# Kernel optimization log

Measured on AMD Instinct MI355X. Metric: run time of the kernel, lower is better.

The kernel has to match this reference:

```python
import math
import jax, jax.numpy as jnp
from jax import lax

D_MODEL = 1024
BATCH = 8
SEQ = 2048
DEPTH = 1
DEC_BATCH = 16
DEC_SEQ = 32
PAST_LEN = 2048

CHUNK = 64
Q_BLOCK = 128
DA_HEADS = 8
DA_HD = 64
DA_V = 2 * DA_HD
LRU_W = D_MODEL
LRU_BLOCKS = 8
LRU_BW = LRU_W // LRU_BLOCKS
CONV_W = 4
LRU_C = 8.0
XA_HEADS = 4
XA_HD = 256
N_MEM = 256
N_BUCKETS = 32
MAX_DISTANCE = 128
D_FF = ((8 * D_MODEL + 3 * 256 - 1) // (3 * 256)) * 256
N_BRANCH = 3
EPS = 1e-6
DA_QK_W = DA_HEADS * 2 * DA_HD
DA_V_W = DA_HEADS * DA_V
XA_W = XA_HEADS * XA_HD
IN_SPLITS = (DA_QK_W, 2 * DA_QK_W, 2 * DA_QK_W + DA_V_W, 2 * DA_QK_W + DA_V_W + LRU_W, 2 * DA_QK_W + DA_V_W + 2 * LRU_W)
IN_W = 2 * DA_QK_W + DA_V_W + 2 * LRU_W + XA_W


def rms_norm(x, g):
    x32 = x.astype(jnp.float32)
    y = x32 * lax.rsqrt(jnp.mean(x32 * x32, axis=-1, keepdims=True) + EPS)
    return (y * g.astype(jnp.float32)).astype(x.dtype)


def rel_bucket(rel):
    half = N_BUCKETS // 2
    max_exact = half // 2
    n = jnp.abs(rel)
    nf = jnp.maximum(n, 1).astype(jnp.float32)
    large = max_exact + (jnp.log(nf / max_exact) / math.log(MAX_DISTANCE / max_exact) * (half - max_exact)).astype(jnp.int32)
    large = jnp.minimum(large, half - 1)
    return jnp.where(rel > 0, half, 0) + jnp.where(n < max_exact, n, large)


def rel_bias(q_pos, k_pos, rel_table):
    b = rel_bucket(k_pos[None, :] - q_pos[:, None])
    return jnp.moveaxis(rel_table[b], -1, 0).astype(jnp.float32)


def diff_attention(q, k, v, q_pos, k_pos, rel_table, lam, subln_g, lambda_init):
    logits = jnp.einsum("bqhcd,bkhcd->bhcqk", q, k).astype(jnp.float32) * (DA_HD ** -0.5)
    logits = logits + rel_bias(q_pos, k_pos, rel_table)[None, :, None]
    visible = (k_pos[None, :] // CHUNK) <= (q_pos[:, None] // CHUNK)
    logits = jnp.where(visible, logits, -1e30)
    p = jax.nn.softmax(logits, axis=-1)
    w = p[:, :, 0] - lam * p[:, :, 1]
    out = jnp.einsum("bhqk,bkhe->bqhe", w.astype(v.dtype), v)
    return rms_norm(out, subln_g) * (1.0 - lambda_init)


def blocked_queries(attend, q, q_pos):
    B, S = q.shape[:2]
    nb = S // Q_BLOCK
    qb = jnp.moveaxis(q.reshape((B, nb, Q_BLOCK) + q.shape[2:]), 1, 0)
    pb = q_pos.reshape(nb, Q_BLOCK)
    out = lax.map(lambda a: attend(a[0], a[1]), (qb, pb))
    return jnp.moveaxis(out, 0, 1).reshape((B, S) + out.shape[3:])


def lru_combine(left, right):
    a_l, b_l = left
    a_r, b_r = right
    return a_l * a_r, a_r * b_l + b_r


def rglru_branch(xb, gb, conv_state, h0, conv_w, conv_b, w_rg_a, b_rg_a, w_rg_x, b_rg_x, rg_lambda):
    B, S, _ = xb.shape
    xpad = jnp.concatenate([conv_state.astype(xb.dtype), xb], axis=1)
    xc = conv_b + sum(xpad[:, j:j + S] * conv_w[j] for j in range(CONV_W))
    new_conv = xpad[:, -(CONV_W - 1):]
    xh = xc.reshape(B, S, LRU_BLOCKS, LRU_BW)
    r = jax.nn.sigmoid((jnp.einsum("bsni,nij->bsnj", xh, w_rg_a).reshape(B, S, LRU_W) + b_rg_a).astype(jnp.float32))
    i = jax.nn.sigmoid((jnp.einsum("bsni,nij->bsnj", xh, w_rg_x).reshape(B, S, LRU_W) + b_rg_x).astype(jnp.float32))
    log_a = -LRU_C * r * jax.nn.softplus(-rg_lambda.astype(jnp.float32))
    a = jnp.exp(log_a)
    mult = jnp.sqrt(-jnp.expm1(2.0 * log_a))
    u = mult * (i * xc.astype(jnp.float32))
    u = u.at[:, 0].add(a[:, 0] * h0.astype(jnp.float32))
    _, h = lax.associative_scan(lru_combine, (a, u), axis=1)
    out = h.astype(xb.dtype) * jax.nn.gelu(gb)
    return out, new_conv, h[:, -1]


def memory_kv(mem, g, w_mem_kv):
    B, M, _ = mem.shape
    kv = (rms_norm(mem, g) @ w_mem_kv).reshape(B, M, 2, XA_HEADS, XA_HD)
    return kv[:, :, 0], kv[:, :, 1]


def cross_attention(q, mem_k, mem_v):
    logits = jnp.einsum("bqhd,bmhd->bhqm", q, mem_k).astype(jnp.float32) * (XA_HD ** -0.5)
    p = jax.nn.softmax(logits, axis=-1)
    return jnp.einsum("bhqm,bmhd->bqhd", p.astype(mem_v.dtype), mem_v)


def layer_forward(x, pos, past_k, past_v, past_pos, conv_state, h0, mem_k, mem_v, rel_table, lp, lambda_init):
    B, S, _ = x.shape
    h = rms_norm(x, lp["norm_mix"])
    q, k, v, xb, gb, qc = jnp.split(h @ lp["w_in"], IN_SPLITS, axis=-1)
    q = q.reshape(B, S, DA_HEADS, 2, DA_HD)
    k = k.reshape(B, S, DA_HEADS, 2, DA_HD)
    v = v.reshape(B, S, DA_HEADS, DA_V)
    if past_k is None:
        k_all, v_all, k_pos = k, v, pos
    else:
        k_all = jnp.concatenate([past_k.astype(k.dtype), k], axis=1)
        v_all = jnp.concatenate([past_v.astype(v.dtype), v], axis=1)
        k_pos = jnp.concatenate([past_pos, pos])
    lam = (jnp.exp(jnp.sum(lp["lambda_q1"] * lp["lambda_k1"]).astype(jnp.float32))
           - jnp.exp(jnp.sum(lp["lambda_q2"] * lp["lambda_k2"]).astype(jnp.float32)) + lambda_init)

    def attend(qq, pp):
        return diff_attention(qq, k_all, v_all, pp, k_pos, rel_table, lam, lp["subln_g"], lambda_init)

    if S > Q_BLOCK:
        a_out = blocked_queries(attend, q, pos)
    else:
        a_out = attend(q, pos)
    if conv_state is None:
        conv_state = jnp.zeros((B, CONV_W - 1, LRU_W), xb.dtype)
        h0 = jnp.zeros((B, LRU_W), jnp.float32)
    b_out, new_conv, h_last = rglru_branch(xb, gb, conv_state, h0, lp["conv_w"], lp["conv_b"], lp["w_rg_a"],
                                           lp["b_rg_a"], lp["w_rg_x"], lp["b_rg_x"], lp["rg_lambda"])
    c_out = cross_attention(qc.reshape(B, S, XA_HEADS, XA_HD), mem_k.astype(x.dtype), mem_v.astype(x.dtype))
    ya = a_out.reshape(B, S, DA_V_W) @ lp["w_proj_a"]
    yb = b_out @ lp["w_proj_b"]
    yc = c_out.reshape(B, S, XA_W) @ lp["w_proj_c"]
    gates = jax.nn.sigmoid((h @ lp["w_gate"] + lp["b_gate"]).astype(jnp.float32)).astype(x.dtype)
    gates = gates.reshape(B, S, N_BRANCH, D_MODEL)
    merged = gates[:, :, 0] * ya + gates[:, :, 1] * yb + gates[:, :, 2] * yc
    x = x + merged @ lp["w_out"]
    h2 = rms_norm(x, lp["norm_ffn"])
    g_ff, u_ff = jnp.split(h2 @ lp["w_ffn_in"], 2, axis=-1)
    x = x + (jax.nn.silu(g_ff) * u_ff) @ lp["w_ffn_out"]
    return x, k, v, new_conv, h_last


def setup_inputs(seed: int = 0) -> dict:
    key = jax.random.key(seed)
    ks = jax.random.split(key, 40)
    f32 = jnp.float32
    nrm = lambda i, shape, s: jax.random.normal(ks[i], shape, f32) * s
    gain = lambda i, shape: 1.0 + 0.05 * jax.random.normal(ks[i], shape, f32)
    u = jax.random.uniform(ks[39], (DEPTH, LRU_W), f32, 0.9, 0.999)
    s = u ** (1.0 / LRU_C)
    return {
        "x_prompt": nrm(0, (BATCH, SEQ, D_MODEL), 1.0),
        "x_sample": nrm(1, (DEC_BATCH, DEC_SEQ, D_MODEL), 1.0),
        "mem_prompt": nrm(2, (BATCH, N_MEM, D_MODEL), 1.0),
        "cache_k": nrm(3, (DEPTH, DEC_BATCH, PAST_LEN, DA_HEADS, 2, DA_HD), 1.0),
        "cache_v": nrm(4, (DEPTH, DEC_BATCH, PAST_LEN, DA_HEADS, DA_V), 1.0),
        "state_conv": nrm(5, (DEPTH, DEC_BATCH, CONV_W - 1, LRU_W), 1.0),
        "state_lru": nrm(6, (DEPTH, DEC_BATCH, LRU_W), 0.5),
        "cache_mem_k": nrm(7, (DEPTH, DEC_BATCH, N_MEM, XA_HEADS, XA_HD), 1.0),
        "cache_mem_v": nrm(8, (DEPTH, DEC_BATCH, N_MEM, XA_HEADS, XA_HD), 1.0),
        "rel_table": nrm(9, (N_BUCKETS, DA_HEADS), 0.5),
        "norm_mix": gain(10, (DEPTH, D_MODEL)),
        "w_in": nrm(11, (DEPTH, D_MODEL, IN_W), D_MODEL ** -0.5),
        "lambda_q1": nrm(12, (DEPTH, DA_HD), 0.1),
        "lambda_k1": nrm(13, (DEPTH, DA_HD), 0.1),
        "lambda_q2": nrm(14, (DEPTH, DA_HD), 0.1),
        "lambda_k2": nrm(15, (DEPTH, DA_HD), 0.1),
        "subln_g": gain(16, (DEPTH, DA_V)),
        "conv_w": nrm(17, (DEPTH, CONV_W, LRU_W), CONV_W ** -0.5),
        "conv_b": nrm(18, (DEPTH, LRU_W), 0.01),
        "w_rg_a": nrm(19, (DEPTH, LRU_BLOCKS, LRU_BW, LRU_BW), LRU_BW ** -0.5),
        "b_rg_a": nrm(20, (DEPTH, LRU_W), 0.01),
        "w_rg_x": nrm(21, (DEPTH, LRU_BLOCKS, LRU_BW, LRU_BW), LRU_BW ** -0.5),
        "b_rg_x": nrm(22, (DEPTH, LRU_W), 0.01),
        "rg_lambda": jnp.log(s / (1.0 - s)),
        "norm_mem": gain(23, (DEPTH, D_MODEL)),
        "w_mem_kv": nrm(24, (DEPTH, D_MODEL, 2 * XA_W), D_MODEL ** -0.5),
        "w_proj_a": nrm(25, (DEPTH, DA_V_W, D_MODEL), DA_V_W ** -0.5),
        "w_proj_b": nrm(26, (DEPTH, LRU_W, D_MODEL), LRU_W ** -0.5),
        "w_proj_c": nrm(27, (DEPTH, XA_W, D_MODEL), XA_W ** -0.5),
        "w_gate": nrm(28, (DEPTH, D_MODEL, N_BRANCH * D_MODEL), D_MODEL ** -0.5),
        "b_gate": nrm(29, (DEPTH, N_BRANCH * D_MODEL), 0.01),
        "w_out": nrm(30, (DEPTH, D_MODEL, D_MODEL), D_MODEL ** -0.5),
        "norm_ffn": gain(31, (DEPTH, D_MODEL)),
        "w_ffn_in": nrm(32, (DEPTH, D_MODEL, 2 * D_FF), D_MODEL ** -0.5),
        "w_ffn_out": nrm(33, (DEPTH, D_FF, D_MODEL), D_FF ** -0.5),
        "norm_final": gain(34, (D_MODEL,)),
    }


def reference(x_prompt, x_sample, mem_prompt, cache_k, cache_v, state_conv, state_lru, cache_mem_k, cache_mem_v,
              rel_table, norm_mix, w_in, lambda_q1, lambda_k1, lambda_q2, lambda_k2, subln_g, conv_w, conv_b,
              w_rg_a, b_rg_a, w_rg_x, b_rg_x, rg_lambda, norm_mem, w_mem_kv, w_proj_a, w_proj_b, w_proj_c,
              w_gate, b_gate, w_out, norm_ffn, w_ffn_in, w_ffn_out, norm_final):
    past_len = cache_k.shape[2]
    pos_p = jnp.arange(x_prompt.shape[1], dtype=jnp.int32)
    past_pos = jnp.arange(past_len, dtype=jnp.int32)
    pos_s = past_len + jnp.arange(x_sample.shape[1], dtype=jnp.int32)
    xp, xs = x_prompt, x_sample
    kp_l, vp_l, cp_l, hp_l, mkp_l, mvp_l = [], [], [], [], [], []
    ks_l, vs_l, cs_l, hs_l = [], [], [], []
    for l in range(DEPTH):
        lambda_init = 0.8 - 0.6 * math.exp(-0.3 * l)
        lp = dict(norm_mix=norm_mix[l], w_in=w_in[l], lambda_q1=lambda_q1[l], lambda_k1=lambda_k1[l],
                  lambda_q2=lambda_q2[l], lambda_k2=lambda_k2[l], subln_g=subln_g[l], conv_w=conv_w[l],
                  conv_b=conv_b[l], w_rg_a=w_rg_a[l], b_rg_a=b_rg_a[l], w_rg_x=w_rg_x[l], b_rg_x=b_rg_x[l],
                  rg_lambda=rg_lambda[l], w_proj_a=w_proj_a[l], w_proj_b=w_proj_b[l], w_proj_c=w_proj_c[l],
                  w_gate=w_gate[l], b_gate=b_gate[l], w_out=w_out[l], norm_ffn=norm_ffn[l],
                  w_ffn_in=w_ffn_in[l], w_ffn_out=w_ffn_out[l])
        mk, mv = memory_kv(mem_prompt, norm_mem[l], w_mem_kv[l])
# ... rest of the reference not shown
```

## Files before the change

### kernel.hip

```cpp
#include <hip/hip_runtime.h>
#include <cstdio>
#include <cstdint>

#ifndef MK_N_LAUNCHES
#define MK_N_LAUNCHES 1
#endif

#define LAS __attribute__((address_space(3)))
#define GAS __attribute__((address_space(1)))
typedef unsigned short bf16_t;
typedef short bf16x8 __attribute__((ext_vector_type(8)));
typedef short s16x4 __attribute__((ext_vector_type(4)));
typedef float f32x2 __attribute__((ext_vector_type(2)));
typedef float f32x4 __attribute__((ext_vector_type(4)));
typedef float f32x16 __attribute__((ext_vector_type(16)));
typedef unsigned u32x2 __attribute__((ext_vector_type(2)));
typedef unsigned u32x4 __attribute__((ext_vector_type(4)));
typedef __bf16 bf16x2_t __attribute__((ext_vector_type(2)));

constexpr int DM = 1024, TP = 16384, TS = 512, TT = TP + TS, TMEM = 2048, TALL = TT + TMEM;
constexpr int SEQ = 2048, NBATCH = 8, DSEQ = 32, DBATCH = 16, PAST = 2048;
constexpr int INW = 6144, GATEW = 3072, DFF = 2816;
constexpr float EPS = 1e-6f;
constexpr float LOG2E = 1.4426950408889634f;
// ... 89 lines not shown
#define PG8_SCHED __builtin_amdgcn_sched_barrier(0)
#define PG8_ZERO() do { _Pragma("unroll") for (int a = 0; a < 2; ++a) _Pragma("unroll") for (int b = 0; b < 2; ++b) _Pragma("unroll") for (int m = 0; m < 4; ++m) _Pragma("unroll") for (int n = 0; n < 2; ++n) acc[a][b][m][n] = (f32x4){0.f, 0.f, 0.f, 0.f}; } while (0)
    Unit cur, nxt; int ui = 0;
    if (!S.next(0, cur)) return;
    f32x4 acc[2][2][4][2];
    PG8_ZERO();
    bf16x8 At[4][2], B0[2][2], B1[2][2];
    const char* cA = cur.A; const char* cB = cur.B;
    PG8_STAGE(PG8_SB(0, 0), cB, voffB); PG8_STAGE(PG8_SB(0, 1), cB + hstep, voffB); PG8_STAGE(PG8_SA(0, 0), cA, voffA); PG8_STAGE(PG8_SA(0, 1), cA + hstep, voffA);
    if (wr == 1) PG8_BAR;
    PG8_WAIT_V(2); PG8_BAR;
    PG8_STAGE(PG8_SB(1, 0), cB + kstep, voffB); PG8_STAGE(PG8_SA(1, 0), cA + kstep, voffA); PG8_STAGE(PG8_SB(1, 1), cB + hstep + kstep, voffB);
    PG8_WAIT_V(6); PG8_BAR;
    for (;;) {
        const bool has_next = S.next(ui + 1, nxt);
        const char* nA = has_next ? nxt.A : cA; const char* nB = has_next ? nxt.B : cB;
        for (int t = 0; t < nt; t += 2) {
            const bool last = (t == nt - 2);
            const char* a1 = cA + (size_t)(t + 1) * kstep;
            const char* a2 = last ? nA : cA + (size_t)(t + 2) * kstep; const char* b2 = last ? nB : cB + (size_t)(t + 2) * kstep;
            const char* a3 = a2 + kstep; const char* b3 = b2 + kstep;
            PG8_LDB(B0, 0, 0); PG8_LDB(B1, 0, 1); PG8_SCHED; PG8_LDA(At, 0, 0); PG8_STAGE(PG8_SA(1, 1), a1 + hstep, voffA);
            PG8_WAIT_V(8); PG8_WAIT_L(0); PG8_BAR; PG8_MMA(0, 0, At, B0); PG8_MMA(0, 1, At, B1); PG8_BAR; PG8_SCHED;
            PG8_LDA(At, 0, 1); PG8_STAGE(PG8_SB(0, 0), b2, voffB); PG8_STAGE(PG8_SB(0, 1), b2 + hstep, voffB); PG8_STAGE(PG8_SA(0, 0), a2, voffA);
            PG8_WAIT_V(8); PG8_WAIT_L(0); PG8_BAR; PG8_MMA(1, 0, At, B0); PG8_MMA(1, 1, At, B1); PG8_BAR; PG8_SCHED;
            PG8_LDB(B0, 1, 0); PG8_LDB(B1, 1, 1); PG8_SCHED; PG8_LDA(At, 1, 0); PG8_STAGE(PG8_SA(0, 1), a2 + hstep, voffA);
            PG8_WAIT_V(8); PG8_WAIT_L(0); PG8_BAR; PG8_MMA(0, 0, At, B0); PG8_MMA(0, 1, At, B1); PG8_BAR; PG8_SCHED;
            PG8_LDA(At, 1, 1); PG8_STAGE(PG8_SB(1, 0), b3, voffB); PG8_STAGE(PG8_SB(1, 1), b3 + hstep, voffB); PG8_STAGE(PG8_SA(1, 0), a3, voffA);
            PG8_WAIT_V(8); PG8_WAIT_L(0); PG8_BAR; PG8_MMA(1, 0, At, B0); PG8_MMA(1, 1, At, B1); PG8_BAR; PG8_SCHED;
        }
        if (wr == 0) PG8_BAR;
        const bool zero = E(acc, cur, wr, wc, fr, fq);
        if (!has_next) break;
        if (zero) PG8_ZERO();
        cur = nxt; cA = nA; cB = nB; ++ui;
        if (wr == 1) PG8_BAR;
    }
    PG8_WAIT_V(0);
    PG8_BAR;
#undef PG8_SA
#undef PG8_SB
#undef PG8_STAGE
#undef PG8_LDA
#undef PG8_LDB
#undef PG8_MMA
#undef PG8_WAIT_V
#undef PG8_WAIT_L
#undef PG8_BAR
#undef PG8_SCHED
#undef PG8_ZERO
}
}

#define TILE_FOR(...) \
    _Pragma("unroll") for (int ai = 0; ai < 2; ++ai) _Pragma("unroll") for (int m = 0; m < 4; ++m) { const int row = rowb + ai * 128 + m * 16; \
    _Pragma("unroll") for (int bj = 0; bj < 2; ++bj) { const int col = colb + bj * 128; f32x4& v0 = acc[ai][bj][m][0]; f32x4& v1 = acc[ai][bj][m][1]; __VA_ARGS__ } }

#define XB_TMO      128
#define XB_XCNT(j)  (256  + 64 * (j))
#define XB_XSUB(j)  (1280 + 64 * (j))
#define XB_XGEN(j)  (2304 + 64 * (j))
#define XB_TOP      3328
#define XB_TOPGEN   3392
#define XCD_BAR_WORDS 3456
#define XB_SPIN_CAP (1u << 18)
__device__ __forceinline__ unsigned xb_ld(unsigned* p)              { return __hip_atomic_load(p, __ATOMIC_RELAXED, __HIP_MEMORY_SCOPE_AGENT); }
__device__ __forceinline__ unsigned xb_add(unsigned* p, unsigned v) { return __hip_atomic_fetch_add(p, v, __ATOMIC_RELAXED, __HIP_MEMORY_SCOPE_AGENT); }
// ... 91 lines not shown
        if (r < I3) { transpose_item(a.in[I_WPA], 1024, 1024, (bf16_t*)(ws + WS_WP), r / 32, r % 32, 32 * (r % 32), nullptr, scr, lane); continue; } r -= I3;
        if (r < I3) { transpose_item(a.in[I_WPB], 1024, 1024, (bf16_t*)(ws + WS_WP), r / 32, r % 32, 1024 + 32 * (r % 32), nullptr, scr, lane); continue; } r -= I3;
        if (r < I3) { transpose_item(a.in[I_WPC], 1024, 1024, (bf16_t*)(ws + WS_WP), r / 32, r % 32, 2048 + 32 * (r % 32), nullptr, scr, lane); continue; } r -= I3;
        if (r < I3) { transpose_item(a.in[I_WOUT], 1024, 1024, (bf16_t*)(ws + WS_WO), r / 32, r % 32, 32 * (r % 32), nullptr, scr, lane); continue; } r -= I3;
        if (r < I7) { const int nb = r % 176, n0 = 32 * nb; const int ch0 = n0 < DFF ? n0 : n0 - DFF; const int dst = 256 * (ch0 / 128) + (n0 < DFF ? 0 : 128) + (ch0 % 128);
            transpose_item(a.in[I_WFI], 1024, 2 * DFF, (bf16_t*)(ws + WS_WFI), r / 176, nb, dst, a.in[I_NFFN], scr, lane); continue; } r -= I7;
        if (r < I8) { transpose_item(a.in[I_WFO], DFF, 1024, (bf16_t*)(ws + WS_WFO), r / 32, r % 32, 32 * (r % 32), nullptr, scr, lane); continue; } r -= I8;
        if (r < I9) { const int n = r / 8, s = r % 8;
          transpose_item(a.in[I_WRGA] + (size_t)n * 128 * 128, 128, 128, (bf16_t*)(ws + WS_WRG) + (size_t)n * 128 * 128, s / 4, s % 4, 32 * (s % 4), nullptr, scr, lane); continue; } r -= I9;
        { const int n = r / 8, s = r % 8;
          transpose_item(a.in[I_WRGX] + (size_t)n * 128 * 128, 128, 128, (bf16_t*)(ws + WS_WRG) + (size_t)(8 + n) * 128 * 128, s / 4, s % 4, 32 * (s % 4), nullptr, scr, lane); }
    }
    bf16_t* XN = (bf16_t*)(ws + WS_XN);
    for (int m = gw; m < TALL; m += NGW) {
        if (m < TP) norm_row_bf16(a.in[I_XP] + (size_t)m * DM, a.in[I_NMIX], XN + (size_t)m * DM, lane);
        else if (m < TT) norm_row_bf16(a.in[I_XS] + (size_t)(m - TP) * DM, a.in[I_NMIX], XN + (size_t)m * DM, lane);
        else norm_row_bf16(a.in[I_MEM] + (size_t)(m - TT) * DM, a.in[I_NMEM], XN + (size_t)m * DM, lane);
    }
}

struct Sched1 {
    const char* A; const char* B; int G, c;
    __device__ __forceinline__ bool next(int i, pg8::Unit& u) const {
        const int L = i * G + c;
        if (L < 66 * 36) { int pm, pn; pg8::tile_order(L, 66, 36, pm, pn); u.pm = pm; u.pn = pn; u.kind = pn >> 2;
            u.A = A + (size_t)pm * 256 * 1024 * 2; u.B = B + (size_t)pn * 256 * 1024 * 2; return true; }
        const int L2 = L - 66 * 36;
        if (L2 < 64) { int pm, pn; pg8::tile_order(L2, 8, 8, pm, pn); u.pm = pm; u.pn = pn; u.kind = 9;
            u.A = A + (size_t)(66 + pm) * 256 * 1024 * 2; u.B = B + (size_t)(36 + pn) * 256 * 1024 * 2; return true; }
        return false;
    }
};
struct Epi1 {
    bf16_t *Q, *Kb, *Vb, *XB, *GG, *QC, *G, *MK, *MV; float* out; const float* bgate;
    __device__ __forceinline__ bool operator()(f32x4 (&acc)[2][2][4][2], const pg8::Unit& u, int wr, int wc, int fr, int fq) const {
        const int rowb = u.pm * 256 + wr * 64 + fr, colb = (u.pn & 3) * 256 + wc * 32 + 8 * fq;
        const int kind = u.kind;
        if (kind == 0) { TILE_FOR( *(u32x4*)(Q + (size_t)row * DM + col) = pack8(v0 * QSCALE, v1 * QSCALE); ) }
        else if (kind == 1 || kind == 2) {
            bf16_t* B = kind == 1 ? Kb : Vb; const size_t op = kind == 1 ? O_KP : O_VP, os = kind == 1 ? O_KS : O_VS;
            TILE_FOR( *(u32x4*)(B + (size_t)row * DM + col) = pack8(v0, v1);
                      float* o = out + (row < TP ? op + (size_t)row * DM : os + (size_t)(row - TP) * DM) + col; *(f32x4*)o = v0; *(f32x4*)(o + 4) = v1; ) }
        else if (kind == 3) {
            TILE_FOR( *(u32x4*)(XB + (size_t)row * DM + col) = pack8(v0, v1);
                      if (row < TP) { const int s = row & (SEQ - 1); if (s >= SEQ - 3) { float* o = out + O_CP + (size_t)((row >> 11) * 3 + (s - (SEQ - 3))) * DM + col; *(f32x4*)o = v0; *(f32x4*)(o + 4) = v1; } }
                      else { const int rs = row - TP, s = rs & (DSEQ - 1); if (s >= DSEQ - 3) { float* o = out + O_CS + (size_t)((rs >> 5) * 3 + (s - (DSEQ - 3))) * DM + col; *(f32x4*)o = v0; *(f32x4*)(o + 4) = v1; } } ) }
        else if (kind == 4) {
            TILE_FOR( f32x4 g0, g1;
                      _Pragma("unroll") for (int j = 0; j < 4; ++j) { g0[j] = gelu_tanh(v0[j]); g1[j] = gelu_tanh(v1[j]); }
                      *(u32x4*)(GG + (size_t)row * DM + col) = pack8(g0, g1); ) }
        else if (kind == 5) { TILE_FOR( *(u32x4*)(QC + (size_t)row * DM + col) = pack8(v0 * CSCALE, v1 * CSCALE); ) }
        else if (kind <= 8) {
            const int gofs = (kind - 6) * 1024;
            TILE_FOR( const f32x4 b0 = *(const f32x4*)(bgate + gofs + col); const f32x4 b1 = *(const f32x4*)(bgate + gofs + col + 4); f32x4 g0, g1;
                      _Pragma("unroll") for (int j = 0; j < 4; ++j) { g0[j] = sigmoidf_(v0[j] + b0[j]); g1[j] = sigmoidf_(v1[j] + b1[j]); }
                      *(u32x4*)(G + (size_t)row * GATEW + gofs + col) = pack8(g0, g1); ) }
        else {
            bf16_t* B = u.pn < 4 ? MK : MV; const size_t ob = u.pn < 4 ? O_MKP : O_MVP;
            TILE_FOR( *(u32x4*)(B + (size_t)row * DM + col) = pack8(v0, v1);
                      float* o = out + ob + (size_t)row * DM + col; *(f32x4*)o = v0; *(f32x4*)(o + 4) = v1; ) }
        return true;
    }
};

struct Sched2 {
    const char* A0; const char* A1; const char* A2; const char* B; int G, c;
    __device__ __forceinline__ bool next(int i, pg8::Unit& u) const {
        const int j = i / 3, br = i - 3 * j; const int L = j * G + c;
        if (L >= 64 * 4) return false;
        int pm, pn; pg8::tile_order(L, 64, 4, pm, pn); u.pm = pm; u.pn = pn; u.kind = br;
        u.A = (br == 0 ? A0 : br == 1 ? A1 : A2) + (size_t)pm * 256 * 1024 * 2; u.B = B + (size_t)(br * 1024 + pn * 256) * 1024 * 2; return true;
    }
};
struct Epi2 {
    const bf16_t* G; bf16_t* MG; float* P;
    __device__ __forceinline__ bool operator()(f32x4 (&acc)[2][2][4][2], const pg8::Unit& u, int wr, int wc, int fr, int fq) const {
        const int rowb = u.pm * 256 + wr * 64 + fr, colb = u.pn * 256 + wc * 32 + 8 * fq;
        const int br = u.kind;
        TILE_FOR( const u32x4 gc = *(const u32x4*)(G + (size_t)row * GATEW + br * 1024 + col); float c[8]; unpack8(gc, c);
                  float* pp = P + (size_t)row * DM + col; f32x4 o0, o1;
                  _Pragma("unroll") for (int j = 0; j < 4; ++j) { o0[j] = v0[j] * c[j]; o1[j] = v1[j] * c[4 + j]; }
                  if (br > 0) { o0 += *(const f32x4*)pp; o1 += *(const f32x4*)(pp + 4); }
                  if (br < 2) { *(f32x4*)pp = o0; *(f32x4*)(pp + 4) = o1; }
                  else *(u32x4*)(MG + (size_t)row * DM + col) = pack8(o0, o1); )
        return true;
    }
};

struct SchedT {
    const char* A; const char* B; int nM, nN, K, G, c;
    __device__ __forceinline__ bool next(int i, pg8::Unit& u) const {
        const int L = i * G + c; if (L >= nM * nN) return false;
        int pm, pn; pg8::tile_order(L, nM, nN, pm, pn); u.pm = pm; u.pn = pn; u.kind = 0;
        u.A = A + (size_t)pm * 256 * K * 2; u.B = B + (size_t)pn * 256 * K * 2; return true;
    }
};
struct Epi3 {
    const float* xp; const float* xs; float* X1; bf16_t* X1B; float* SS;
    __device__ __forceinline__ bool operator()(f32x4 (&acc)[2][2][4][2], const pg8::Unit& u, int wr, int wc, int fr, int fq) const {
        const int rowb = u.pm * 256 + wr * 64 + fr, colb = u.pn * 256 + wc * 32 + 8 * fq;
#pragma unroll
        for (int ai = 0; ai < 2; ++ai)
#pragma unroll
            for (int m = 0; m < 4; ++m) { const int row = rowb + ai * 128 + m * 16; float ss = 0.f;
                const float* xr = row < TP ? xp + (size_t)row * DM : xs + (size_t)(row - TP) * DM;
#pragma unroll
                for (int bj = 0; bj < 2; ++bj) { const int col = colb + bj * 128;
                    const f32x4 a0 = acc[ai][bj][m][0] + *(const f32x4*)(xr + col), a1 = acc[ai][bj][m][1] + *(const f32x4*)(xr + col + 4);
                    *(f32x4*)(X1 + (size_t)row * DM + col) = a0; *(f32x4*)(X1 + (size_t)row * DM + col + 4) = a1;
                    *(u32x4*)(X1B + (size_t)row * DM + col) = pack8(a0, a1);
                    ss += (a0[0] * a0[0] + a0[1] * a0[1]) + (a0[2] * a0[2] + a0[3] * a0[3]) + (a1[0] * a1[0] + a1[1] * a1[1]) + (a1[2] * a1[2] + a1[3] * a1[3]); }
                ss += __shfl_xor(ss, 16); ss += __shfl_xor(ss, 32);
                if (fq == 0) SS[(size_t)row * 16 + u.pn * 4 + wc] = ss; }
        return true;
    }
};
struct Epi4 {
    const float* SS; bf16_t* ACT;
    __device__ __forceinline__ bool operator()(f32x4 (&acc)[2][2][4][2], const pg8::Unit& u, int wr, int wc, int fr, int fq) const {
        const int rowb = u.pm * 256 + wr * 64 + fr, colb = u.pn * 128 + wc * 32 + 8 * fq;
#pragma unroll
        for (int ai = 0; ai < 2; ++ai)
#pragma unroll
            for (int m = 0; m < 4; ++m) { const int row = rowb + ai * 128 + m * 16;
                const f32x4 p = *(const f32x4*)(SS + (size_t)row * 16 + 4 * fq); float s = (p[0] + p[1]) + (p[2] + p[3]);
                s += __shfl_xor(s, 16); s += __shfl_xor(s, 32);
                const float rstd = 1.0f / sqrtf(s * (1.0f / 1024.0f) + EPS);
                f32x4 o0, o1;
#pragma unroll
                for (int j = 0; j < 4; ++j) { const float g0 = acc[ai][0][m][0][j] * rstd, u0 = acc[ai][1][m][0][j] * rstd, g1 = acc[ai][0][m][1][j] * rstd, u1 = acc[ai][1][m][1][j] * rstd;
                    o0[j] = g0 * sigmoidf_(g0) * u0; o1[j] = g1 * sigmoidf_(g1) * u1; }
                *(u32x4*)(ACT + (size_t)row * DFF + colb) = pack8(o0, o1); }
        return true;
    }
};
struct Epi5 {
    float* X1;
    __device__ __forceinline__ bool operator()(f32x4 (&acc)[2][2][4][2], const pg8::Unit& u, int wr, int wc, int fr, int fq) const {
        const int rowb = u.pm * 256 + wr * 64 + fr, colb = u.pn * 256 + wc * 32 + 8 * fq;
        TILE_FOR( float* p = X1 + (size_t)row * DM + col; const f32x4 a0 = v0 + *(const f32x4*)p, a1 = v1 + *(const f32x4*)(p + 4); *(f32x4*)p = a0; *(f32x4*)(p + 4) = a1; )
        return true;
    }
};


template <int NSEG, class Fin>
__device__ __forceinline__ void tail_gemm(LAS unsigned char* lds, const bf16_t* A0, const bf16_t* A1, const bf16_t* A2, const bf16_t* Bt, const int Kseg, const bf16_t* G, const Fin& fin, int G_, int bx) {
    const int tid = threadIdx.x, wid = __builtin_amdgcn_readfirstlane(tid >> 6), lane = tid & 63, fr = lane & 15, fq = lane >> 4;
    const int ksl = Kseg / 8, kbase = wid * ksl;
    LAS float* part = (LAS float*)lds;
    for (int tile = bx; tile < 256; tile += G_) {
        const int rt = tile >> 4, ct = tile & 15, r0 = TP + rt * 32, c0 = ct * 64;
        f32x4 tot[2][4];
#pragma unroll
        for (int m = 0; m < 2; ++m)
#pragma unroll
            for (int n = 0; n < 4; ++n) tot[m][n] = (f32x4){0.f, 0.f, 0.f, 0.f};
#pragma unroll
        for (int seg = 0; seg < NSEG; ++seg) {
            const bf16_t* A = seg == 0 ? A0 : seg == 1 ? A1 : A2;
            f32x4 acc[2][4];
#pragma unroll
            for (int m = 0; m < 2; ++m)
#pragma unroll
                for (int n = 0; n < 4; ++n) acc[m][n] = (f32x4){0.f, 0.f, 0.f, 0.f};
            const bf16_t* ap = A + (size_t)(r0 + fr) * Kseg + kbase + 8 * fq;
            const bf16_t* wp = Bt + (size_t)(seg * 1024 + c0 + fr) * Kseg + kbase + 8 * fq;
#pragma unroll 2
            for (int kk = 0; kk < ksl; kk += 32) {
                bf16x8 af[2], wf[4];
#pragma unroll
                for (int m = 0; m < 2; ++m) af[m] = *(const bf16x8*)(ap + (size_t)(16 * m) * Kseg + kk);
#pragma unroll
                for (int n = 0; n < 4; ++n) wf[n] = *(const bf16x8*)(wp + (size_t)(16 * n) * Kseg + kk);
#pragma unroll
                for (int m = 0; m < 2; ++m)
#pragma unroll
                    for (int n = 0; n < 4; ++n) acc[m][n] = __builtin_amdgcn_mfma_f32_16x16x32_bf16(wf[n], af[m], acc[m][n], 0, 0, 0);
            }
            if (G) {
#pragma unroll
                for (int m = 0; m < 2; ++m)
#pragma unroll
                    for (int n = 0; n < 4; ++n) { const u32x2 g = *(const u32x2*)(G + (size_t)(r0 + 16 * m + fr) * GATEW + seg * 1024 + c0 + 16 * n + 4 * fq);
                        tot[m][n][0] += acc[m][n][0] * bf_lo(g.x); tot[m][n][1] += acc[m][n][1] * bf_hi(g.x); tot[m][n][2] += acc[m][n][2] * bf_lo(g.y); tot[m][n][3] += acc[m][n][3] * bf_hi(g.y); }
            } else {
#pragma unroll
                for (int m = 0; m < 2; ++m)
#pragma unroll
                    for (int n = 0; n < 4; ++n) tot[m][n] += acc[m][n];
            }
        }
#pragma unroll
        for (int m = 0; m < 2; ++m)
#pragma unroll
            for (int n = 0; n < 4; ++n) *(LAS f32x4*)(part + wid * 2048 + (16 * m + fr) * 64 + 16 * n + 4 * fq) = tot[m][n];
        __syncthreads();
        { const int row = tid >> 4, c4 = tid & 15;
          f32x4 v = *(const LAS f32x4*)(part + row * 64 + c4 * 4);
#pragma unroll
          for (int w = 1; w < 8; ++w) v += *(const LAS f32x4*)(part + w * 2048 + row * 64 + c4 * 4);
// ... 410 lines not shown
                  C.BO[off] = (bf16_t)(pk_bf16(hv * gg, 0.f) & 0xffffu); } }
          __syncthreads();
          if (seg == 3) CAR[c] = hv; }
    }
    __syncthreads();
    if (tid < 128) a.out[(smp ? O_HS : O_HP) + (size_t)b * 1024 + n * 128 + tid] = CAR[tid];
    __syncthreads();
}


__device__ __forceinline__ void lru_unit_p(const P2Ctx& C, int b, int n, int chq) {
    LAS unsigned char* lds = C.lds; const int tid = C.tid, lane = C.lane, wid = C.wid;
    const Args& a = *C.a;
    const size_t t0 = (size_t)(b * SEQ);
    LAS unsigned char* XC = lds;
    LAS float* AA = (LAS float*)(lds + 65536);
    LAS float* UU = (LAS float*)(lds + 98304);
    LAS float* SEG = (LAS float*)(lds + EXTRA_OFF + 9216);
    LAS float* CAR = (LAS float*)(lds + EXTRA_OFF + 13312);
    const int r32 = lane & 31, hi = lane >> 5;
    const int chl = chq * 32 + r32, chg = n * 128 + chl;
    const bf16_t* wpa = C.WRG + ((size_t)n * 128 + chl) * 128 + hi * 8; const bf16_t* wpx = wpa + (size_t)8 * 128 * 128;
    const float ba = a.in[I_BRGA][chg], bx = a.in[I_BRGX][chg];
    const float sp8 = 8.0f * log1pf(expf(-a.in[I_RGL][chg]));
    const int cg = tid & 15, run = tid >> 4;
    if (tid < 32) CAR[tid] = 0.f;
    for (int ck = 0; ck < 8; ++ck) {
        { float cw[4][8], cb8[8];
          { const float* cbp = a.in[I_CONVB] + n * 128 + cg * 8; const f32x4 c0 = *(const f32x4*)cbp, c1 = *(const f32x4*)(cbp + 4);
            cb8[0] = c0[0]; cb8[1] = c0[1]; cb8[2] = c0[2]; cb8[3] = c0[3]; cb8[4] = c1[0]; cb8[5] = c1[1]; cb8[6] = c1[2]; cb8[7] = c1[3]; }
#pragma unroll
          for (int j = 0; j < 4; ++j) { const float* cwp = a.in[I_CONVW] + j * 1024 + n * 128 + cg * 8; const f32x4 c0 = *(const f32x4*)cwp, c1 = *(const f32x4*)(cwp + 4);
              cw[j][0] = c0[0]; cw[j][1] = c0[1]; cw[j][2] = c0[2]; cw[j][3] = c0[3]; cw[j][4] = c1[0]; cw[j][5] = c1[1]; cw[j][6] = c1[2]; cw[j][7] = c1[3]; }
#pragma unroll 1
          for (int sr = 0; sr < 2; ++sr) { const int tk0 = run * 8 + sr * 4, tt0 = ck * 256 + tk0;
              u32x4 rows[7];
#pragma unroll
              for (int i = 0; i < 7; ++i) { const int ts = tt0 - 3 + i; rows[i] = ts >= 0 ? *(const u32x4*)(C.XB + (t0 + ts) * DM + n * 128 + cg * 8) : (u32x4){0u, 0u, 0u, 0u}; }
              float xc[4][8];
#pragma unroll
              for (int t = 0; t < 4; ++t)
#pragma unroll
                  for (int e = 0; e < 8; ++e) xc[t][e] = cb8[e];
#pragma unroll
              for (int i = 0; i < 7; ++i) { float x[8]; unpack8(rows[i], x);
#pragma unroll
                  for (int j = 0; j < 4; ++j) { const int t = i - j;
                      if (t >= 0 && t < 4) {
#pragma unroll
                          for (int e = 0; e < 8; ++e) xc[t][e] += cw[j][e] * x[e]; } } }
#pragma unroll
              for (int t = 0; t < 4; ++t) { const int tok = tk0 + t; u32x4 w; w.x = pk_bf16(xc[t][0], xc[t][1]); w.y = pk_bf16(xc[t][2], xc[t][3]); w.z = pk_bf16(xc[t][4], xc[t][5]); w.w = pk_bf16(xc[t][6], xc[t][7]);
                  *(LAS u32x4*)(XC + tok * 256 + ((cg ^ (tok & 15)) << 4)) = w; } } }
        __syncthreads();
        f32x16 da, dx;
#pragma unroll
        for (int r = 0; r < 16; ++r) { da[r] = 0.f; dx[r] = 0.f; }
        { const int tokA = wid * 32 + r32;
#pragma unroll
          for (int ks = 0; ks < 8; ++ks) { const bf16x8 xf = *(const LAS bf16x8*)(XC + tokA * 256 + (((2 * ks + hi) ^ (tokA & 15)) << 4));
              const bf16x8 wa = *(const bf16x8*)(wpa + ks * 16), wx = *(const bf16x8*)(wpx + ks * 16);
              da = MFMA32(xf, wa, da); dx = MFMA32(xf, wx, dx); } }
#pragma unroll
        for (int r = 0; r < 16; ++r) { const int tokl = wid * 32 + crow(r, hi);
            const float xcv = bf2f(*(const LAS bf16_t*)(XC + tokl * 256 + (((chl >> 3) ^ (tokl & 15)) << 4) + (chl & 7) * 2));
            const float rg = sigmoidf_(da[r] + ba), ig = sigmoidf_(dx[r] + bx);
            const float log_a = -sp8 * rg;
            const float x2 = 2.0f * log_a;
            const float om = x2 > -0.25f ? -x2 * (1.0f + x2 * (0.5f + x2 * (0.16666667f + x2 * (0.041666668f + x2 * 0.0083333333f)))) : 1.0f - fexp2(x2 * LOG2E);
            AA[tokl * 32 + r32] = fexp2(log_a * LOG2E); UU[tokl * 32 + r32] = sqrtf(om) * (ig * xcv); }
        __syncthreads();
        { const int c = tid & 31, seg = tid >> 5;
          float A = 1.f, B = 0.f;
#pragma unroll
          for (int t = 0; t < 16; ++t) { const int tok = seg * 16 + t; const float av = AA[tok * 32 + c], uv = UU[tok * 32 + c]; B = av * B + uv; A *= av; }
          SEG[(seg * 32 + c) * 2] = A; SEG[(seg * 32 + c) * 2 + 1] = B;
          __syncthreads();
          float hin = CAR[c];
          for (int s = 0; s < seg; ++s) hin = SEG[(s * 32 + c) * 2] * hin + SEG[(s * 32 + c) * 2 + 1];
          float hv = hin;
          const size_t off0 = (t0 + ck * 256 + seg * 16) * DM + n * 128 + chq * 32 + c;
          bf16_t gg[16];
#pragma unroll
          for (int t = 0; t < 16; ++t) gg[t] = C.GG[off0 + (size_t)t * DM];
#pragma unroll
          for (int t = 0; t < 16; ++t) { const int tok = seg * 16 + t; const float av = AA[tok * 32 + c], uv = UU[tok * 32 + c]; hv = av * hv + uv;
              C.BO[off0 + (size_t)t * DM] = (bf16_t)(pk_bf16(hv * bf2f(gg[t]), 0.f) & 0xffffu); }
          __syncthreads();
          if (seg == 15) CAR[c] = hv; }
    }
    __syncthreads();
    if (tid < 32) a.out[O_HP + (size_t)b * 1024 + n * 128 + chq * 32 + tid] = CAR[tid];
    __syncthreads();
}

constexpr int P2_N_LRU_P = 256, P2_N_B = 128, P2_N_A = 1024, P2_N_CP = 512, P2_N_CS = 64, P2_N_LRU_S = 128;
constexpr int P2_NITEMS = P2_N_LRU_P + P2_N_B + P2_N_A + P2_N_CP + P2_N_CS + P2_N_LRU_S;
__device__ __forceinline__ void p2_mixers(const Args& a, LAS unsigned char* lds, int tid, int lane, int wid, int rep) {
    unsigned char* ws0 = a.ws;
    { LAS float* lut = (LAS float*)(lds + LUT_OFF);
      for (int e = tid; e < 8 * 256; e += 512) { const int h = e >> 8, rel = (e & 255) - 192; const int nn = rel < 0 ? -rel : rel;
          int bk = nn < 8 ? nn : (nn >= 91 ? 15 : nn >= 64 ? 14 : nn >= 46 ? 13 : nn >= 32 ? 12 : nn >= 23 ? 11 : nn >= 16 ? 10 : nn >= 12 ? 9 : 8);
          if (rel > 0) bk += 16;
          lut[e] = a.in[I_REL][bk * 8 + h] * LOG2E; }
      if (tid < 64) { float d1 = a.in[I_LQ1][tid] * a.in[I_LK1][tid], d2 = a.in[I_LQ2][tid] * a.in[I_LK2][tid]; d1 = wave_sum(d1); d2 = wave_sum(d2);
          if (tid == 0) *(LAS float*)(lds + LAM_OFF) = expf(d1) - expf(d2) + LAMBDA_INIT; } }
    __syncthreads();
    unsigned* queue = (unsigned*)(ws0 + WS_CTL) + CW_QUEUE + 64 * rep;
    volatile LAS unsigned* slot = (volatile LAS unsigned*)(lds + MISC_OFF + 64);
    for (;;) {
        if (tid == 0) *slot = __hip_atomic_fetch_add(queue, 1u, __ATOMIC_RELAXED, __HIP_MEMORY_SCOPE_AGENT);
        __syncthreads();
        int it = (int)*slot;
        __syncthreads();
        if (it >= P2_NITEMS) break;
        int tid_ = tid; asm volatile("" : "+v"(tid_));
        unsigned char* ws = ws0; asm volatile("" : "+s"(ws));
        P2Ctx C; C.a = &a; C.lds = lds; C.tid = tid_; C.lane = tid_ & 63; C.wid = __builtin_amdgcn_readfirstlane(tid_ >> 6);
        C.Q = (const bf16_t*)(ws + WS_Q); C.Kb = (const bf16_t*)(ws + WS_K); C.Vb = (const bf16_t*)(ws + WS_V); C.XB = (const bf16_t*)(ws + WS_XB); C.GG = (const bf16_t*)(ws + WS_GG);
        C.QC = (const bf16_t*)(ws + WS_QC); C.MK = (const bf16_t*)(ws + WS_MK); C.MV = (const bf16_t*)(ws + WS_MV); C.WRG = (const bf16_t*)(ws + WS_WRG);
        C.AO = (bf16_t*)(ws + WS_AO); C.BO = (bf16_t*)(ws + WS_BO); C.CO = (bf16_t*)(ws + WS_CO);
#ifndef UNIT_MASK
#define UNIT_MASK 0xFF
#endif
        if (it < P2_N_LRU_P) { if (UNIT_MASK & 1) lru_unit_p(C, it >> 5, (it >> 2) & 7, it & 3); continue; } it -= P2_N_LRU_P;
        if (it < P2_N_B) { if (UNIT_MASK & 2) attnB_unit(C, it >> 3, it & 7); continue; } it -= P2_N_B;
        if (it < P2_N_A) { const int qb = 15 - (it >> 6), bh = it & 63; if (UNIT_MASK & 4) attnA_unit(C, bh >> 3, bh & 7, qb); continue; } it -= P2_N_A;
        if (it < P2_N_CP) { const int qblk = it & 15, bh = it >> 4; if (UNIT_MASK & 8) attnC_unit<false>(C, bh >> 2, bh & 3, qblk); continue; } it -= P2_N_CP;
        if (it < P2_N_CS) { if (UNIT_MASK & 16) attnC_unit<true>(C, it >> 2, it & 3, 0); continue; } it -= P2_N_CS;
        if (UNIT_MASK & 1) lru_unit(C, 8 + (it >> 3), it & 7);
    }
}

__device__ __forceinline__ void p7_final(const Args& a, int gw, int NGW, int lane) {
    const float* X2 = (const float*)(a.ws + WS_X1);
    const f32x4* gr = (const f32x4*)a.in[I_NFIN] + lane;
    for (int mrow = gw; mrow < TT; mrow += NGW) {
        const f32x4* xr = (const f32x4*)(X2 + (size_t)mrow * DM) + lane;
        f32x4 v[4]; float s = 0.f;
#pragma unroll
        for (int j = 0; j < 4; ++j) { v[j] = xr[64 * j]; s += (v[j].x * v[j].x + v[j].y * v[j].y) + (v[j].z * v[j].z + v[j].w * v[j].w); }
        const float rstd = 1.0f / sqrtf(wave_sum(s) * (1.0f / 1024.0f) + EPS);
        f32x4* o = (f32x4*)(a.out + (mrow < TP ? O_YP + (size_t)mrow * DM : O_YS + (size_t)(mrow - TP) * DM)) + lane;
#pragma unroll
        for (int j = 0; j < 4; ++j) { const f32x4 g = gr[64 * j]; o[64 * j] = v[j] * rstd * g; }
    }
}

constexpr int N_PHASES = 8;
__global__ void __launch_bounds__(NWAVES * 64, 2) fwd_kernel(Args args) {
    __shared__ __attribute__((aligned(16))) unsigned char lds_raw[LDS_BYTES];
    LAS unsigned char* lds = (LAS unsigned char*)lds_raw;
    const int tid = threadIdx.x, lane = tid & 63, wave = __builtin_amdgcn_readfirstlane(tid >> 6);
    const int G = gridDim.x, bx = blockIdx.x;
    const int vcu = (G % 8 == 0) ? (bx % 8) * (G / 8) + bx / 8 : bx;
    const int gw = vcu * NWAVES + wave, NGW = G * NWAVES;
    unsigned char* ws = args.ws;
    unsigned* ctl = (unsigned*)(ws + WS_CTL);
    for (int u = tid; u < (LDS_BYTES - EXTRA_OFF) / 4; u += NWAVES * 64) ((LAS unsigned*)(lds + EXTRA_OFF))[u] = 0u;
    __syncthreads();
    XcdBarrier bar; bar.bar = ctl + CW_BAR; bar.x = 0; bar.st = nullptr;
    if (MK_N_LAUNCHES == 1) bar = xcd_barrier_post(ctl + CW_BAR, (volatile LAS unsigned*)(lds + MISC_OFF + 32));
    const int lo = args.ph_lo, hi = args.ph_hi;
#ifndef PH_MASK
#define PH_MASK 0xFF
#endif
#define IN(k) (((PH_MASK >> (k)) & 1) && lo <= (k) && (k) < hi)
#define SEAM(k) do { if (IN(k) && IN((k) + 1)) xcd_barrier(bar); } while (0)

#ifndef DUP_MASK
#define DUP_MASK 0
#endif
#define PHASE(k, ...) do { if (IN(k)) { { const int rep_ = 0; (void)rep_; __VA_ARGS__ } if ((DUP_MASK >> (k)) & 1) { xcd_barrier(bar); { const int rep_ = 1; (void)rep_; __VA_ARGS__ } } } SEAM(k); } while (0)

    PHASE(0, p0_prologue(args, lds, gw, NGW, wave, lane); );
    PHASE(1,
        Sched1 S{(const char*)(ws + WS_XN), (const char*)(ws + WS_WCAT), G, bx};
        Epi1 E{(bf16_t*)(ws + WS_Q), (bf16_t*)(ws + WS_K), (bf16_t*)(ws + WS_V), (bf16_t*)(ws + WS_XB), (bf16_t*)(ws + WS_GG), (bf16_t*)(ws + WS_QC), (bf16_t*)(ws + WS_G),
               (bf16_t*)(ws + WS_MK), (bf16_t*)(ws + WS_MV), args.out, args.in[I_BGATE]};
        pg8::gemm_phase(lds, 1024, S, E); );
    PHASE(2, p2_mixers(args, lds, tid, lane, wave, rep_); );
    PHASE(3,
        Sched2 S{(const char*)(ws + WS_AO), (const char*)(ws + WS_BO), (const char*)(ws + WS_CO), (const char*)(ws + WS_WP), G, bx};
        Epi2 E{(const bf16_t*)(ws + WS_G), (bf16_t*)(ws + WS_MG), (float*)(ws + WS_X1)};
        pg8::gemm_phase(lds, 1024, S, E);
        Fin3 F{(bf16_t*)(ws + WS_MG)};
        tail_gemm<3>(lds, (const bf16_t*)(ws + WS_AO), (const bf16_t*)(ws + WS_BO), (const bf16_t*)(ws + WS_CO), (const bf16_t*)(ws + WS_WP), 1024, (const bf16_t*)(ws + WS_G), F, G, bx); );
    PHASE(4,
        SchedT S{(const char*)(ws + WS_MG), (const char*)(ws + WS_WO), 64, 4, 1024, G, bx};
        Epi3 E{args.in[I_XP], args.in[I_XS], (float*)(ws + WS_X1), (bf16_t*)(ws + WS_X1B), (float*)(ws + WS_SS)};
        pg8::gemm_phase(lds, 1024, S, E);
        Fin4 F{args.in[I_XS], (float*)(ws + WS_X1), (bf16_t*)(ws + WS_X1B), (float*)(ws + WS_SS)};
        tail_gemm<1>(lds, (const bf16_t*)(ws + WS_MG), nullptr, nullptr, (const bf16_t*)(ws + WS_WO), 1024, nullptr, F, G, bx); );
    PHASE(5,
        SchedT S{(const char*)(ws + WS_X1B), (const char*)(ws + WS_WFI), 66, 22, 1024, G, bx};
        Epi4 E{(const float*)(ws + WS_SS), (bf16_t*)(ws + WS_ACT)};
        pg8::gemm_phase(lds, 1024, S, E); );
    PHASE(6,
        SchedT S{(const char*)(ws + WS_ACT), (const char*)(ws + WS_WFO), 64, 4, DFF, G, bx};
        Epi5 E{(float*)(ws + WS_X1)};
        pg8::gemm_phase(lds, DFF, S, E);
        Fin6 F{(float*)(ws + WS_X1)};
        tail_gemm<1>(lds, (const bf16_t*)(ws + WS_ACT), nullptr, nullptr, (const bf16_t*)(ws + WS_WFO), DFF, nullptr, F, G, bx); );
    PHASE(7, p7_final(args, gw, NGW, lane); );
#undef PHASE
#undef IN
#undef SEAM
}

extern "C" void kernel_launch(void* const* d_in, const int* in_sizes, int n_in, void* d_out, int out_size, void* d_ws, size_t ws_size, hipStream_t stream) {
    static int grid = 0;
    if (grid == 0) {
        if (n_in != 36 || out_size != (int)O_END || ws_size < WS_END) { fprintf(stderr, "kernel_launch: unexpected problem (n_in %d, out %d, ws %zu); nothing launched\n", n_in, out_size, ws_size); grid = -1; return; }
        int dev = 0, cus = 0;
        if (hipGetDevice(&dev) != hipSuccess || hipDeviceGetAttribute(&cus, hipDeviceAttributeMultiprocessorCount, dev) != hipSuccess) { grid = -1; return; }
        int per_cu = 0;
        if (hipOccupancyMaxActiveBlocksPerMultiprocessor(&per_cu, (const void*)fwd_kernel, NWAVES * 64, 0) != hipSuccess || per_cu < 1)
// ... 13 lines not shown
```

Before: 1.377 ms.

## Carry gated branch accumulators in registers across output-projection GEMMs; hoist LRU loads

The merge epilogue no longer writes and re-reads fp32 per-branch partial sums in X1. Instead it keeps the MFMA accumulator alive across the three branch GEMMs: it rescales by the current gate divided by the next branch's gate and only zeroes after the last branch. A per-epilogue ZERO_AFTER flag controls this in the GEMM loop. The change also hoists weight fragment and GG gate loads earlier in the LRU unit, raises unroll factors in the tail GEMM and conv loop, and adds an off-by-default DUPU duplication macro for timing. The gate division relies on clamped reciprocals, which adds rounding error and extra bf16 MG stores per branch.

New measurement: 1.362 ms. Within noise of the previous version (-1.1%).

```diff
diff --git a/kernel.hip b/kernel.hip
--- a/kernel.hip
+++ b/kernel.hip
@@ -145,7 +145,7 @@
         if (wr == 0) PG8_BAR;
         const bool zero = E(acc, cur, wr, wc, fr, fq);
         if (!has_next) break;
-        if (zero) PG8_ZERO();
+        if (Epi::ZERO_AFTER || zero) PG8_ZERO();
         cur = nxt; cA = nA; cB = nB; ++ui;
         if (wr == 1) PG8_BAR;
     }
@@ -303,6 +303,7 @@
     }
 };
 struct Epi1 {
+    static constexpr bool ZERO_AFTER = true;
     bf16_t *Q, *Kb, *Vb, *XB, *GG, *QC, *G, *MK, *MV; float* out; const float* bgate;
     __device__ __forceinline__ bool operator()(f32x4 (&acc)[2][2][4][2], const pg8::Unit& u, int wr, int wc, int fr, int fq) const {
         const int rowb = u.pm * 256 + wr * 64 + fr, colb = (u.pn & 3) * 256 + wc * 32 + 8 * fq;
@@ -344,17 +345,20 @@
     }
 };
 struct Epi2 {
-    const bf16_t* G; bf16_t* MG; float* P;
+    static constexpr bool ZERO_AFTER = false;
+    const bf16_t* G; bf16_t* MG;
     __device__ __forceinline__ bool operator()(f32x4 (&acc)[2][2][4][2], const pg8::Unit& u, int wr, int wc, int fr, int fq) const {
         const int rowb = u.pm * 256 + wr * 64 + fr, colb = u.pn * 256 + wc * 32 + 8 * fq;
-        const int br = u.kind;
-        TILE_FOR( const u32x4 gc = *(const u32x4*)(G + (size_t)row * GATEW + br * 1024 + col); float c[8]; unpack8(gc, c);
-                  float* pp = P + (size_t)row * DM + col; f32x4 o0, o1;
-                  _Pragma("unroll") for (int j = 0; j < 4; ++j) { o0[j] = v0[j] * c[j]; o1[j] = v1[j] * c[4 + j]; }
-                  if (br > 0) { o0 += *(const f32x4*)pp; o1 += *(const f32x4*)(pp + 4); }
-                  if (br < 2) { *(f32x4*)pp = o0; *(f32x4*)(pp + 4) = o1; }
-                  else *(u32x4*)(MG + (size_t)row * DM + col) = pack8(o0, o1); )
-        return true;
+        const int br = u.kind; const bool last = br == 2;
+        TILE_FOR( const bf16_t* gp = G + (size_t)row * GATEW + br * 1024 + col;
+                  const u32x4 gc = *(const u32x4*)gp; const u32x4 gn = *(const u32x4*)(gp + 1024);
+                  float c[8], n[8]; unpack8(gc, c); unpack8(gn, n); f32x4 o0, o1;
+                  _Pragma("unroll") for (int j = 0; j < 8; ++j) { c[j] = fmaxf(c[j], 1e-30f); n[j] = last ? 1.0f : fmaxf(n[j], 1e-30f); }
+                  _Pragma("unroll") for (int j = 0; j < 4; ++j) { v0[j] *= c[j] * frcp(n[j]); v1[j] *= c[4 + j] * frcp(n[4 + j]); }
+                  _Pragma("unroll") for (int j = 0; j < 4; ++j) { o0[j] = v0[j] * n[j]; o1[j] = v1[j] * n[4 + j]; }
+                  *(u32x4*)(MG + (size_t)row * DM + col) = pack8(o0, o1);
+                  if (bj == 1) asm volatile("" ::: "memory"); )
+        return last;
     }
 };
 
@@ -367,6 +371,7 @@
     }
 };
 struct Epi3 {
+    static constexpr bool ZERO_AFTER = true;
     const float* xp; const float* xs; float* X1; bf16_t* X1B; float* SS;
     __device__ __forceinline__ bool operator()(f32x4 (&acc)[2][2][4][2], const pg8::Unit& u, int wr, int wc, int fr, int fq) const {
         const int rowb = u.pm * 256 + wr * 64 + fr, colb = u.pn * 256 + wc * 32 + 8 * fq;
@@ -387,6 +392,7 @@
     }
 };
 struct Epi4 {
+    static constexpr bool ZERO_AFTER = true;
     const float* SS; bf16_t* ACT;
     __device__ __forceinline__ bool operator()(f32x4 (&acc)[2][2][4][2], const pg8::Unit& u, int wr, int wc, int fr, int fq) const {
         const int rowb = u.pm * 256 + wr * 64 + fr, colb = u.pn * 128 + wc * 32 + 8 * fq;
@@ -406,6 +412,7 @@
     }
 };
 struct Epi5 {
+    static constexpr bool ZERO_AFTER = true;
     float* X1;
     __device__ __forceinline__ bool operator()(f32x4 (&acc)[2][2][4][2], const pg8::Unit& u, int wr, int wc, int fr, int fq) const {
         const int rowb = u.pm * 256 + wr * 64 + fr, colb = u.pn * 256 + wc * 32 + 8 * fq;
@@ -437,7 +444,7 @@
                 for (int n = 0; n < 4; ++n) acc[m][n] = (f32x4){0.f, 0.f, 0.f, 0.f};
             const bf16_t* ap = A + (size_t)(r0 + fr) * Kseg + kbase + 8 * fq;
             const bf16_t* wp = Bt + (size_t)(seg * 1024 + c0 + fr) * Kseg + kbase + 8 * fq;
-#pragma unroll 2
+#pragma unroll 4
             for (int kk = 0; kk < ksl; kk += 32) {
                 bf16x8 af[2], wf[4];
 #pragma unroll
@@ -914,7 +921,7 @@
 #pragma unroll
           for (int j = 0; j < 4; ++j) { const float* cwp = a.in[I_CONVW] + j * 1024 + n * 128 + cg * 8; const f32x4 c0 = *(const f32x4*)cwp, c1 = *(const f32x4*)(cwp + 4);
               cw[j][0] = c0[0]; cw[j][1] = c0[1]; cw[j][2] = c0[2]; cw[j][3] = c0[3]; cw[j][4] = c1[0]; cw[j][5] = c1[1]; cw[j][6] = c1[2]; cw[j][7] = c1[3]; }
-#pragma unroll 1
+#pragma unroll
           for (int sr = 0; sr < 2; ++sr) { const int tk0 = run * 8 + sr * 4, tt0 = ck * 256 + tk0;
               u32x4 rows[7];
 #pragma unroll
@@ -934,6 +941,9 @@
 #pragma unroll
               for (int t = 0; t < 4; ++t) { const int tok = tk0 + t; u32x4 w; w.x = pk_bf16(xc[t][0], xc[t][1]); w.y = pk_bf16(xc[t][2], xc[t][3]); w.z = pk_bf16(xc[t][4], xc[t][5]); w.w = pk_bf16(xc[t][6], xc[t][7]);
                   *(LAS u32x4*)(XC + tok * 256 + ((cg ^ (tok & 15)) << 4)) = w; } } }
+        bf16x8 wa[8], wx[8];
+#pragma unroll
+        for (int ks = 0; ks < 8; ++ks) { wa[ks] = *(const bf16x8*)(wpa + ks * 16); wx[ks] = *(const bf16x8*)(wpx + ks * 16); }
         __syncthreads();
         f32x16 da, dx;
 #pragma unroll
@@ -941,8 +951,7 @@
         { const int tokA = wid * 32 + r32;
 #pragma unroll
           for (int ks = 0; ks < 8; ++ks) { const bf16x8 xf = *(const LAS bf16x8*)(XC + tokA * 256 + (((2 * ks + hi) ^ (tokA & 15)) << 4));
-              const bf16x8 wa = *(const bf16x8*)(wpa + ks * 16), wx = *(const bf16x8*)(wpx + ks * 16);
-              da = MFMA32(xf, wa, da); dx = MFMA32(xf, wx, dx); } }
+              da = MFMA32(xf, wa[ks], da); dx = MFMA32(xf, wx[ks], dx); } }
 #pragma unroll
         for (int r = 0; r < 16; ++r) { const int tokl = wid * 32 + crow(r, hi);
             const float xcv = bf2f(*(const LAS bf16_t*)(XC + tokl * 256 + (((chl >> 3) ^ (tokl & 15)) << 4) + (chl & 7) * 2));
@@ -953,6 +962,10 @@
             AA[tokl * 32 + r32] = fexp2(log_a * LOG2E); UU[tokl * 32 + r32] = sqrtf(om) * (ig * xcv); }
         __syncthreads();
         { const int c = tid & 31, seg = tid >> 5;
+          const size_t off0 = (t0 + ck * 256 + seg * 16) * DM + n * 128 + chq * 32 + c;
+          bf16_t gg[16];
+#pragma unroll
+          for (int t = 0; t < 16; ++t) gg[t] = C.GG[off0 + (size_t)t * DM];
           float A = 1.f, B = 0.f;
 #pragma unroll
           for (int t = 0; t < 16; ++t) { const int tok = seg * 16 + t; const float av = AA[tok * 32 + c], uv = UU[tok * 32 + c]; B = av * B + uv; A *= av; }
@@ -961,10 +974,6 @@
           float hin = CAR[c];
           for (int s = 0; s < seg; ++s) hin = SEG[(s * 32 + c) * 2] * hin + SEG[(s * 32 + c) * 2 + 1];
           float hv = hin;
-          const size_t off0 = (t0 + ck * 256 + seg * 16) * DM + n * 128 + chq * 32 + c;
-          bf16_t gg[16];
-#pragma unroll
-          for (int t = 0; t < 16; ++t) gg[t] = C.GG[off0 + (size_t)t * DM];
 #pragma unroll
           for (int t = 0; t < 16; ++t) { const int tok = seg * 16 + t; const float av = AA[tok * 32 + c], uv = UU[tok * 32 + c]; hv = av * hv + uv;
               C.BO[off0 + (size_t)t * DM] = (bf16_t)(pk_bf16(hv * bf2f(gg[t]), 0.f) & 0xffffu); }
@@ -1005,10 +1014,13 @@
 #ifndef UNIT_MASK
 #define UNIT_MASK 0xFF
 #endif
-        if (it < P2_N_LRU_P) { if (UNIT_MASK & 1) lru_unit_p(C, it >> 5, (it >> 2) & 7, it & 3); continue; } it -= P2_N_LRU_P;
-        if (it < P2_N_B) { if (UNIT_MASK & 2) attnB_unit(C, it >> 3, it & 7); continue; } it -= P2_N_B;
-        if (it < P2_N_A) { const int qb = 15 - (it >> 6), bh = it & 63; if (UNIT_MASK & 4) attnA_unit(C, bh >> 3, bh & 7, qb); continue; } it -= P2_N_A;
-        if (it < P2_N_CP) { const int qblk = it & 15, bh = it >> 4; if (UNIT_MASK & 8) attnC_unit<false>(C, bh >> 2, bh & 3, qblk); continue; } it -= P2_N_CP;
+#ifndef DUPU
+#define DUPU 0
+#endif
+        if (it < P2_N_LRU_P) { if (UNIT_MASK & 1) lru_unit_p(C, it >> 5, (it >> 2) & 7, it & 3); if (DUPU & 1) lru_unit_p(C, it >> 5, (it >> 2) & 7, it & 3); continue; } it -= P2_N_LRU_P;
+        if (it < P2_N_B) { if (UNIT_MASK & 2) attnB_unit(C, it >> 3, it & 7); if (DUPU & 2) attnB_unit(C, it >> 3, it & 7); continue; } it -= P2_N_B;
+        if (it < P2_N_A) { const int qb = 15 - (it >> 6), bh = it & 63; if (UNIT_MASK & 4) attnA_unit(C, bh >> 3, bh & 7, qb); if (DUPU & 4) attnA_unit(C, bh >> 3, bh & 7, qb); continue; } it -= P2_N_A;
+        if (it < P2_N_CP) { const int qblk = it & 15, bh = it >> 4; if (UNIT_MASK & 8) attnC_unit<false>(C, bh >> 2, bh & 3, qblk); if (DUPU & 8) attnC_unit<false>(C, bh >> 2, bh & 3, qblk); continue; } it -= P2_N_CP;
         if (it < P2_N_CS) { if (UNIT_MASK & 16) attnC_unit<true>(C, it >> 2, it & 3, 0); continue; } it -= P2_N_CS;
         if (UNIT_MASK & 1) lru_unit(C, 8 + (it >> 3), it & 7);
     }
@@ -1064,7 +1076,7 @@
     PHASE(2, p2_mixers(args, lds, tid, lane, wave, rep_); );
     PHASE(3,
         Sched2 S{(const char*)(ws + WS_AO), (const char*)(ws + WS_BO), (const char*)(ws + WS_CO), (const char*)(ws + WS_WP), G, bx};
-        Epi2 E{(const bf16_t*)(ws + WS_G), (bf16_t*)(ws + WS_MG), (float*)(ws + WS_X1)};
+        Epi2 E{(const bf16_t*)(ws + WS_G), (bf16_t*)(ws + WS_MG)};
         pg8::gemm_phase(lds, 1024, S, E);
         Fin3 F{(bf16_t*)(ws + WS_MG)};
         tail_gemm<3>(lds, (const bf16_t*)(ws + WS_AO), (const bf16_t*)(ws + WS_BO), (const bf16_t*)(ws + WS_CO), (const bf16_t*)(ws + WS_WP), 1024, (const bf16_t*)(ws + WS_G), F, G, bx); );
```
